# Optimization experiments

Hardware: AMD Instinct MI355X
Metric: run time of the kernel (lower is better)

The kernel has to match this reference:

```python
"""Two layers of a hybrid causal decoder trunk with parallel head groups (Hymba-style).

Each layer has three sandwich-normalised sub-layers (RMSNorm before and after, post-norm output added to the residual):
  1. token mixing: one combined input projection whose columns are split into three head groups
     A = RWKV-7 time mixing (6 heads x 64), B = forgetting attention / FoX (6 heads x 64),
     C = stick-breaking attention (4 heads x 64); group outputs are concatenated (width 1024) and
     passed through one output projection.
  2. cross-attention (4 heads) into 256 fixed memory tokens.
  3. dense SwiGLU FFN (hidden 2816).
No positional encoding: position enters only through the RWKV recurrence, FoX forget gates and stick-breaking.
RWKV-7 value residual: layer 0's RWKV value vectors are shared into later layers.

Inputs: x (BATCH, SEQ, D_MODEL) float32, mem (BATCH, 256, D_MODEL) float32, per-layer weights stacked on a leading DEPTH axis.
Output: (BATCH, SEQ, D_MODEL).
"""
import jax, jax.numpy as jnp
from jax import lax

D_MODEL = 1024
BATCH = 16
SEQ = 2048
DEPTH = 2

HEAD_DIM = 64
A_HEADS = 6
B_HEADS = 6
C_HEADS = 4
A_WIDTH = A_HEADS * HEAD_DIM
B_WIDTH = B_HEADS * HEAD_DIM
C_WIDTH = C_HEADS * HEAD_DIM
MIX_WIDTH = A_WIDTH + B_WIDTH + C_WIDTH
DECAY_LORA = 64
AAA_LORA = 64
GATE_LORA = 128
VRES_LORA = 32
A_COLS = 3 * A_WIDTH + DECAY_LORA + AAA_LORA + GATE_LORA
B_COLS = 3 * B_WIDTH + B_HEADS
C_COLS = 3 * C_WIDTH
IN_COLS = A_COLS + B_COLS + C_COLS
A_SPLITS = (A_WIDTH, 2 * A_WIDTH, 3 * A_WIDTH, 3 * A_WIDTH + DECAY_LORA, 3 * A_WIDTH + DECAY_LORA + AAA_LORA)
B_SPLITS = (B_WIDTH, 2 * B_WIDTH, 3 * B_WIDTH)
C_SPLITS = (C_WIDTH, 2 * C_WIDTH)
MEM_LEN = 256
MEM_HEADS = 4
MEM_HEAD_DIM = D_MODEL // MEM_HEADS
D_FF = -(-(8 * D_MODEL) // (3 * 256)) * 256
Q_BLOCK = 128
RMS_EPS = 1e-6
GN_EPS = 64e-5
ATTN_SCALE = HEAD_DIM ** -0.5
MEM_SCALE = MEM_HEAD_DIM ** -0.5


def _rmsnorm(x, g):
    xf = x.astype(jnp.float32)
    y = xf * lax.rsqrt(jnp.mean(xf * xf, axis=-1, keepdims=True) + RMS_EPS)
    return (y * g.astype(jnp.float32)).astype(x.dtype)


def _split_heads(z, n_heads):
    b, t, _ = z.shape
    return z.reshape(b, t, n_heads, -1).transpose(0, 2, 1, 3)


def _merge_heads(z):
    b, h, t, d = z.shape
    return z.transpose(0, 2, 1, 3).reshape(b, t, h * d)


def _query_blocks(z):
    b, h, t = z.shape[:3]
    z = z.reshape((b, h, t // Q_BLOCK, Q_BLOCK) + z.shape[3:])
    return jnp.moveaxis(z, 2, 0)


def _unblock(o):
    nb, b, h, q, d = o.shape
    return jnp.moveaxis(o, 0, 2).reshape(b, h, nb * q, d)


def _rwkv7_scan(r, w, k, v, a, b):
    """Generalised delta rule S_t = S_{t-1}(diag(w_t) + a_t b_t^T) + v_t k_t^T, y_t = S_t r_t.
    All inputs (B,T,H,N); S is (B,H,N_value,N_key)."""
    bsz, t, h, n = r.shape
    seq_first = lambda u: jnp.moveaxis(u.astype(jnp.float32), 1, 0)

    def step(S, inp):
        r_t, w_t, k_t, v_t, a_t, b_t = inp
        Sa = jnp.einsum('bhij,bhj->bhi', S, a_t)
        S = S * w_t[:, :, None, :] + Sa[..., None] * b_t[:, :, None, :] + v_t[..., None] * k_t[:, :, None, :]
        return S, jnp.einsum('bhij,bhj->bhi', S, r_t)

    S0 = jnp.zeros((bsz, h, n, n), jnp.float32)
    _, y = lax.scan(step, S0, (seq_first(r), seq_first(w), seq_first(k), seq_first(v), seq_first(a), seq_first(b)))
    return jnp.moveaxis(y, 0, 1)


def _rwkv7_mixer(z, mu, w0, w_up, a0, a_up, g_up, k_k, k_a, r_k, gn_g, gn_b, v_first, vres):
    z_prev = jnp.pad(z[:, :-1], ((0, 0), (1, 0), (0, 0)))
    z = z + (z_prev - z) * mu
    r, k, v, wd, ad, gd = jnp.split(z, A_SPLITS, axis=-1)
    w_log = -jax.nn.softplus(-(w0 + jnp.tanh(wd) @ w_up)) - 0.5
    decay = jnp.exp(-jnp.exp(w_log.astype(jnp.float32)))
    a = jax.nn.sigmoid(a0 + ad @ a_up)
    g = jax.nn.sigmoid(gd) @ g_up
    if vres is None:
        v_first = v
    else:
        v_bias, v_down, v_up = vres
        v = v + (v_first - v) * jax.nn.sigmoid(v_bias + (v @ v_down) @ v_up)
    bsz, t, _ = z.shape
    hs = lambda u: u.reshape(bsz, t, A_HEADS, HEAD_DIM)
    kk = hs(k * k_k).astype(jnp.float32)
    kk = kk * lax.rsqrt(jnp.maximum(jnp.sum(kk * kk, axis=-1, keepdims=True), 1e-24))
    k = k * (1.0 + (a - 1.0) * k_a)
    r4, k4, v4, a4 = hs(r), hs(k), hs(v), hs(a)
    y = _rwkv7_scan(r4, hs(decay), k4, v4, -kk, kk * a4.astype(jnp.float32))
    mean = jnp.mean(y, axis=-1, keepdims=True)
    var = jnp.mean(jnp.square(y - mean), axis=-1, keepdims=True)
    y = ((y - mean) * lax.rsqrt(var + GN_EPS)).reshape(bsz, t, A_WIDTH) * gn_g + gn_b
    bonus = (jnp.sum(r4 * k4 * r_k, axis=-1, keepdims=True) * v4).reshape(bsz, t, A_WIDTH)
    return (y.astype(z.dtype) + bonus) * g, v_first


def _fox_mixer(z, f_bias):
    q, k, v, fl = jnp.split(z, B_SPLITS, axis=-1)
    logf = jax.nn.log_sigmoid((fl + f_bias).astype(jnp.float32))
    c = jnp.cumsum(logf, axis=1).transpose(0, 2, 1)
    q, k, v = (_split_heads(u, B_HEADS) for u in (q, k, v))
    t = q.shape[2]
    k_pos = jnp.arange(t)

    def block(args):
        q_blk, c_blk, blk = args
        s = jnp.einsum('bhqd,bhkd->bhqk', q_blk, k).astype(jnp.float32) * ATTN_SCALE
        s = s + c_blk[..., None] - c[:, :, None, :]
        q_pos = blk * Q_BLOCK + jnp.arange(Q_BLOCK)
        s = jnp.where(k_pos[None, :] <= q_pos[:, None], s, -jnp.inf)
        p = jax.nn.softmax(s, axis=-1)
        return jnp.einsum('bhqk,bhkd->bhqd', p.astype(v.dtype), v)

    o = lax.map(block, (_query_blocks(q), _query_blocks(c), jnp.arange(t // Q_BLOCK)))
    return _merge_heads(_unblock(o))


def _stick_breaking_mixer(z):
    q, k, v = jnp.split(z, C_SPLITS, axis=-1)
    q, k, v = (_split_heads(u, C_HEADS) for u in (q, k, v))
    t = q.shape[2]
    k_pos = jnp.arange(t)

    def block(args):
        q_blk, blk = args
        logits = jnp.einsum('bhqd,bhkd->bhqk', q_blk, k).astype(jnp.float32) * ATTN_SCALE
        q_pos = blk * Q_BLOCK + jnp.arange(Q_BLOCK)
        mask = k_pos[None, :] < q_pos[:, None]
        log_rest = jnp.where(mask, jax.nn.log_sigmoid(-logits), 0.0)
        later = lax.cumsum(log_rest, axis=3, reverse=True) - log_rest
        att = jnp.where(mask, jnp.exp(jax.nn.log_sigmoid(logits) + later), 0.0)
        return jnp.einsum('bhqk,bhkd->bhqd', att.astype(v.dtype), v)

    o = lax.map(block, (_query_blocks(q), jnp.arange(t // Q_BLOCK)))
    return _merge_heads(_unblock(o))


def _memory_attention(h, mem_n, wq, wkv, wo):
    q = _split_heads(h @ wq, MEM_HEADS)
    mk, mv = jnp.split(mem_n @ wkv, 2, axis=-1)
    mk, mv = _split_heads(mk, MEM_HEADS), _split_heads(mv, MEM_HEADS)
    s = jnp.einsum('bhqd,bhkd->bhqk', q, mk).astype(jnp.float32) * MEM_SCALE
    p = jax.nn.softmax(s, axis=-1)
    o = jnp.einsum('bhqk,bhkd->bhqd', p.astype(mv.dtype), mv)
    return _merge_heads(o) @ wo


def setup_inputs(seed: int = 0) -> dict:
    key = jax.random.key(seed)
    keys = iter(jax.random.split(key, 48))
    nrm = lambda shape, scale: jax.random.normal(next(keys), shape, jnp.float32) * scale
    uni = lambda shape, lo, hi: jax.random.uniform(next(keys), shape, jnp.float32, lo, hi)
    gain = lambda shape: 1.0 + nrm(shape, 0.02)
    L, D = DEPTH, D_MODEL
    return {
        "x": nrm((BATCH, SEQ, D), 1.0),
        "mem": nrm((BATCH, MEM_LEN, D), 1.0),
        "norm_mix_pre": gain((L, D)),
        "norm_mix_post": gain((L, D)),
        "w_in": nrm((L, D, IN_COLS), D ** -0.5),
        "shift_mu": uni((L, A_COLS), 0.0, 1.0),
        "rwkv_w0": uni((L, A_WIDTH), -6.5, -1.0),
        "rwkv_w_up": nrm((L, DECAY_LORA, A_WIDTH), 0.1 * DECAY_LORA ** -0.5),
        "rwkv_a0": nrm((L, A_WIDTH), 0.1),
        "rwkv_a_up": nrm((L, AAA_LORA, A_WIDTH), 0.5 * AAA_LORA ** -0.5),
        "rwkv_g_up": nrm((L, GATE_LORA, A_WIDTH), GATE_LORA ** -0.5),
        "rwkv_k_k": 0.85 + nrm((L, A_WIDTH), 0.02),
        "rwkv_k_a": gain((L, A_WIDTH)),
        "rwkv_r_k": -0.04 + nrm((L, A_HEADS, HEAD_DIM), 0.02),
        "rwkv_gn_g": gain((L, A_WIDTH)),
        "rwkv_gn_b": nrm((L, A_WIDTH), 0.02),
        "vres_bias": 1.0 + nrm((L - 1, A_WIDTH), 0.1),
        "vres_down": nrm((L - 1, A_WIDTH, VRES_LORA), A_WIDTH ** -0.5),
        "vres_up": nrm((L - 1, VRES_LORA, A_WIDTH), 0.5 * VRES_LORA ** -0.5),
        "fox_f_bias": uni((L, B_HEADS), 1.0, 4.0),
        "w_out": nrm((L, MIX_WIDTH, D), MIX_WIDTH ** -0.5),
        "norm_mem_pre": gain((L, D)),
        "norm_mem_post": gain((L, D)),
        "norm_mem_kv": gain((L, D)),
        "mem_wq": nrm((L, D, D), D ** -0.5),
        "mem_wkv": nrm((L, D, 2 * D), D ** -0.5),
        "mem_wo": nrm((L, D, D), D ** -0.5),
        "norm_ffn_pre": gain((L, D)),
        "norm_ffn_post": gain((L, D)),
        "ffn_w_gu": nrm((L, D, 2 * D_FF), D ** -0.5),
        "ffn_w_down": nrm((L, D_FF, D), D_FF ** -0.5),
    }


def reference(x, mem, norm_mix_pre, norm_mix_post, w_in, shift_mu, rwkv_w0, rwkv_w_up, rwkv_a0, rwkv_a_up,
              rwkv_g_up, rwkv_k_k, rwkv_k_a, rwkv_r_k, rwkv_gn_g, rwkv_gn_b, vres_bias, vres_down, vres_up,
              fox_f_bias, w_out, norm_mem_pre, norm_mem_post, norm_mem_kv, mem_wq, mem_wkv, mem_wo,
              norm_ffn_pre, norm_ffn_post, ffn_w_gu, ffn_w_down):
    v_first = None
    for l in range(DEPTH):
        h = _rmsnorm(x, norm_mix_pre[l])
        z_a, z_b, z_c = jnp.split(h @ w_in[l], (A_COLS, A_COLS + B_COLS), axis=-1)
        vres = None if l == 0 else (vres_bias[l - 1], vres_down[l - 1], vres_up[l - 1])
        y_a, v_first = _rwkv7_mixer(z_a, shift_mu[l], rwkv_w0[l], rwkv_w_up[l], rwkv_a0[l], rwkv_a_up[l],
                                    rwkv_g_up[l], rwkv_k_k[l], rwkv_k_a[l], rwkv_r_k[l], rwkv_gn_g[l],
                                    rwkv_gn_b[l], v_first, vres)
        y_b = _fox_mixer(z_b, fox_f_bias[l])
        y_c = _stick_breaking_mixer(z_c)
        mixed = jnp.concatenate([y_a, y_b, y_c], axis=-1) @ w_out[l]
        x = x + _rmsnorm(mixed, norm_mix_post[l])
        h = _rmsnorm(x, norm_mem_pre[l])
        mem_n = _rmsnorm(mem, norm_mem_kv[l])
        x = x + _rmsnorm(_memory_attention(h, mem_n, mem_wq[l], mem_wkv[l], mem_wo[l]), norm_mem_post[l])
        h = _rmsnorm(x, norm_ffn_pre[l])
        gate, up = jnp.split(h @ ffn_w_gu[l], 2, axis=-1)
        x = x + _rmsnorm((jax.nn.silu(gate) * up) @ ffn_w_down[l], norm_ffn_post[l])
    return x
```

## Files before the change

kernel.hip:

```cpp
#include <hip/hip_runtime.h>
#include <hip/hip_cooperative_groups.h>
#include <cstdio>
#include <cstdint>
namespace cg = cooperative_groups;
__device__ __forceinline__ int fresh_tid() { int t = threadIdx.x; asm volatile("" : "+v"(t)); return t; }
__device__ __forceinline__ int fresh_s(int v) { asm volatile("" : "+s"(v)); return v; }
namespace pg8 {
#define PG8_LAS __attribute__((address_space(3)))
typedef unsigned short bf16_t;
typedef short bf16x8 __attribute__((ext_vector_type(8)));
typedef float f32x4 __attribute__((ext_vector_type(4)));
typedef unsigned u32x4 __attribute__((ext_vector_type(4)));
constexpr int BM = 256, BK = 64, HALF = 128, HTB = HALF * BK * 2  , STAGE_BYTES = 8 * HTB, NXCD = 8, WGM = 8;

__host__ __device__ __forceinline__ int lds_byte(int r, int c) { const int st = (r >> 4) * 2 + (c >> 5), rr = r & 15, cc = c & 31, ob = rr * 64 + cc * 2; return st * 1024 + (ob ^ (((ob >> 9) & 1) << 5)); }
__host__ __device__ __forceinline__ void stage_rc(int b, int& R, int& C) { const int st = b / 1024, sb = b % 1024, swz = sb ^ (((sb >> 9) & 1) << 5); R = (st >> 1) * 16 + swz / 64; C = (st & 1) * 32 + (swz % 64) / 2; }
__host__ __device__ __forceinline__ int perm32(int rho) { const int n = rho >> 4, i = rho & 15; return 8 * (i >> 2) + 4 * n + (i & 3); }

struct Unit { int pm, pn; };
struct Gemm { const bf16_t* A; const bf16_t* Bt; int M, N, K; int lda; int s1, d1, s2, d2; };

struct StaticOrder {
    int nM, nN, nwg, G, c;
    __host__ __device__ void init(int M, int N, int G_, int c_) { nM = M / BM; nN = N / BM; nwg = nM * nN; G = G_; c = c_; }
// ... 197 lines not shown
}

typedef unsigned short bf16_t;
typedef short bf16x8 __attribute__((ext_vector_type(8)));
typedef float f32x4 __attribute__((ext_vector_type(4)));
typedef unsigned u32x4 __attribute__((ext_vector_type(4)));
typedef unsigned u32x2 __attribute__((ext_vector_type(2)));

constexpr int NB = 16, T = 2048, D = 1024, M = NB * T;
constexpr int ZP = 3584;
constexpr int A_COLS = 1408, IN_COLS = 3334, DFF = 2816;
constexpr int MEMR = NB * 256;
constexpr float RMS_EPS = 1e-6f, GN_EPS = 64e-5f;
constexpr float LOG2E = 1.4426950408889634f;
constexpr size_t MiB = 1u << 20;
constexpr size_t WS_CTL = 0, WS_WIN = 1 * MiB, WS_WLORA = 8 * MiB, WS_WOUT = 10 * MiB, WS_WQ = 12 * MiB, WS_WKV = 14 * MiB, WS_WO = 18 * MiB, WS_WGU = 20 * MiB, WS_WDN = 31 * MiB,
                 WS_CBUF = 37 * MiB, WS_FL = 38 * MiB, WS_MKV = 40 * MiB, WS_VFIRST = 56 * MiB, WS_R3 = 80 * MiB, WS_R2 = 144 * MiB, WS_R1 = 240 * MiB, WS_MEMN = 464 * MiB, WS_VFIN = 472 * MiB, WS_GEND = 496 * MiB, WS_SCAL = 502 * MiB, WS_END = 505 * MiB;
constexpr int NTHREADS = 512, NWAVES = 8;
constexpr int LDS_BYTES = 147456;

struct Params { const float* in[31]; float* out; unsigned char* ws; int pad[2]; };

__device__ __forceinline__ float bf2f(bf16_t v) { return __uint_as_float((unsigned)v << 16); }
__device__ __forceinline__ unsigned f2bf(float f) { return pg8::cvt_pk_bf16(f, 0.f) & 0xffffu; }
__device__ __forceinline__ unsigned pk2(float lo, float hi) { return pg8::cvt_pk_bf16(lo, hi); }
__device__ __forceinline__ float lo16(unsigned w) { return __uint_as_float(w << 16); }
__device__ __forceinline__ float hi16(unsigned w) { return __uint_as_float(w & 0xffff0000u); }
#define WS_DPP(x, ctrl) ((x) + __int_as_float(__builtin_amdgcn_update_dpp(0, __float_as_int(x), (ctrl), 0xF, 0xF, true)))
__device__ __forceinline__ float wave_sum(float v) {
    v = WS_DPP(v, 0xB1); v = WS_DPP(v, 0x4E); v = WS_DPP(v, 0x141); v = WS_DPP(v, 0x140);
    const int iv = __float_as_int(v);
    return (__int_as_float(__builtin_amdgcn_readlane(iv, 0)) + __int_as_float(__builtin_amdgcn_readlane(iv, 16))) + (__int_as_float(__builtin_amdgcn_readlane(iv, 32)) + __int_as_float(__builtin_amdgcn_readlane(iv, 48)));
}
__device__ __forceinline__ float sigmoidf_(float x) { return __builtin_amdgcn_rcpf(1.0f + __expf(-x)); }
__device__ __forceinline__ float logsigmoidf_(float x) { return fminf(x, 0.f) - __logf(1.0f + __expf(-fabsf(x))); }

__device__ __forceinline__ int colmap(int mode, int n) {
    if (mode == 1) { if (n < 2560) return n; if (n < 3328) return n + 6; if (n < 3334) return n - 768; return -1; }
    if (mode == 2) { const int tile = n >> 8, w = n & 255; return w < 128 ? tile * 128 + w : DFF + tile * 128 + (w - 128); }
    return n;
}
__device__ __forceinline__ void transpose_item(const float* __restrict__ W, int Nsrc, int K, bf16_t* WT, int nblk, int mode, float* scr, int item, int lane) {
    const int kb = item / nblk, nb = item % nblk, k0 = 64 * kb, n0 = 32 * nb;
    const int src = colmap(mode, n0 + (lane & 31));
#pragma unroll 8
    for (int i = 0; i < 32; ++i) { const int kk = 2 * i + (lane >> 5); scr[kk * 33 + (lane & 31)] = src >= 0 ? W[(size_t)(k0 + kk) * Nsrc + src] : 0.f; }
    asm volatile("s_waitcnt lgkmcnt(0)" ::: "memory");
    const int c = lane & 7;
#pragma unroll
    for (int j = 0; j < 4; ++j) { const int n = (lane >> 3) + 8 * j; const float* s = scr + (8 * c) * 33 + n;
        u32x4 o; o.x = pk2(s[0 * 33], s[1 * 33]); o.y = pk2(s[2 * 33], s[3 * 33]); o.z = pk2(s[4 * 33], s[5 * 33]); o.w = pk2(s[6 * 33], s[7 * 33]);
        *(u32x4*)(WT + (size_t)(n0 + n) * K + k0 + 8 * c) = o; }
    asm volatile("s_waitcnt lgkmcnt(0)" ::: "memory");
}
__device__ __forceinline__ void convert_weights(const Params& p, int l, unsigned char* lds, int gw, int ngw, int lane, int wave) {
    unsigned char* ws = p.ws;
    float* scr = (float*)(lds + wave * 16384);
    constexpr int I_IN = 16 * (ZP / 32), I_SQ = 16 * 32, I_KV = 16 * 64, I_GU = 16 * (2 * DFF / 32), I_DN = (DFF / 64) * 32;
    constexpr int NITEMS = I_IN + 3 * I_SQ + I_KV + I_GU + I_DN;
    for (int it = gw; it < NITEMS; it += ngw) {
        int r = it;
        if (r < I_IN) { transpose_item(p.in[4] + (size_t)l * D * IN_COLS, IN_COLS, D, (bf16_t*)(ws + WS_WIN), ZP / 32, 1, scr, r, lane); continue; } r -= I_IN;
        if (r < I_SQ) { transpose_item(p.in[20] + (size_t)l * D * D, D, D, (bf16_t*)(ws + WS_WOUT), 32, 0, scr, r, lane); continue; } r -= I_SQ;
        if (r < I_SQ) { transpose_item(p.in[24] + (size_t)l * D * D, D, D, (bf16_t*)(ws + WS_WQ), 32, 0, scr, r, lane); continue; } r -= I_SQ;
        if (r < I_SQ) { transpose_item(p.in[26] + (size_t)l * D * D, D, D, (bf16_t*)(ws + WS_WO), 32, 0, scr, r, lane); continue; } r -= I_SQ;
        if (r < I_KV) { transpose_item(p.in[25] + (size_t)l * D * 2 * D, 2 * D, D, (bf16_t*)(ws + WS_WKV), 64, 0, scr, r, lane); continue; } r -= I_KV;
// ... 74 lines not shown

__device__ __forceinline__ void rwkv_pre(const Params& p, int l, int gw, int ngw, int lane) {
    const bf16_t* z = (const bf16_t*)(p.ws + WS_R1); bf16_t* lin = (bf16_t*)p.out; bf16_t* vfirst = (bf16_t*)(p.ws + WS_VFIRST);
    const float* mu = p.in[5] + (size_t)l * A_COLS; const int Kl = l ? 640 : 256;
    constexpr int NU = 4; const int nlanes = ngw * 64;
    for (int base = gw * 64 + lane; base < M * 80; base += NU * nlanes) {
        u32x4 zc[NU], zp[NU]; int tokv[NU], chv[NU]; bool okv[NU];
#pragma unroll
        for (int k = 0; k < NU; ++k) { const int idx = base + k * nlanes; okv[k] = idx < M * 80; const int id2 = okv[k] ? idx : base; tokv[k] = id2 / 80; chv[k] = id2 % 80;
            const int col = chv[k] < 48 ? 768 + 8 * chv[k] : 1152 + 8 * (chv[k] - 48);
            zc[k] = *(const u32x4*)(z + (size_t)tokv[k] * ZP + col);
            zp[k] = (u32x4){0u, 0u, 0u, 0u}; if ((tokv[k] % T) > 0) zp[k] = *(const u32x4*)(z + (size_t)(tokv[k] - 1) * ZP + col); }
#pragma unroll
        for (int k = 0; k < NU; ++k) { const int tok = tokv[k], ch = chv[k];
            const int col = ch < 48 ? 768 + 8 * ch : 1152 + 8 * (ch - 48);
            const f32x4 m0 = *(const f32x4*)(mu + col), m1 = *(const f32x4*)(mu + col + 4);
            float s[8];
            { const float c0 = lo16(zc[k].x), c1 = hi16(zc[k].x), c2 = lo16(zc[k].y), c3 = hi16(zc[k].y), c4 = lo16(zc[k].z), c5 = hi16(zc[k].z), c6 = lo16(zc[k].w), c7 = hi16(zc[k].w);
              s[0] = c0 + (lo16(zp[k].x) - c0) * m0.x; s[1] = c1 + (hi16(zp[k].x) - c1) * m0.y; s[2] = c2 + (lo16(zp[k].y) - c2) * m0.z; s[3] = c3 + (hi16(zp[k].y) - c3) * m0.w;
              s[4] = c4 + (lo16(zp[k].z) - c4) * m1.x; s[5] = c5 + (hi16(zp[k].z) - c5) * m1.y; s[6] = c6 + (lo16(zp[k].w) - c6) * m1.z; s[7] = c7 + (hi16(zp[k].w) - c7) * m1.w; }
            bf16_t* dst;
            if (ch < 48) { dst = (l == 0) ? vfirst + (size_t)tok * 384 + 8 * ch : lin + (size_t)tok * Kl + 256 + 8 * ch; }
            else { const int c2 = 8 * (ch - 48); dst = lin + (size_t)tok * Kl + c2;
                if (c2 < 64) {
#pragma unroll
                    for (int e = 0; e < 8; ++e) s[e] = 1.0f - 2.0f * __builtin_amdgcn_rcpf(__expf(2.0f * s[e]) + 1.0f);
                } else if (c2 >= 128) {
#pragma unroll
                    for (int e = 0; e < 8; ++e) s[e] = sigmoidf_(s[e]);
                } }
            u32x4 o; o.x = pk2(s[0], s[1]); o.y = pk2(s[2], s[3]); o.z = pk2(s[4], s[5]); o.w = pk2(s[6], s[7]);
            if (okv[k]) *(u32x4*)dst = o;
        }
    }
    if (gw < 96) {
        const int b = gw / 6, h = gw % 6; const float* fl = (const float*)(p.ws + WS_FL); float* cb = (float*)(p.ws + WS_CBUF) + (size_t)gw * T;
        const float fb = p.in[19][l * 6 + h]; float carry = 0.f;
        for (int i0 = 0; i0 < 32; i0 += 8) {
            float fv[8];
#pragma unroll
            for (int i = 0; i < 8; ++i) fv[i] = fl[(size_t)(b * T + 64 * (i0 + i) + lane) * 8 + h];
#pragma unroll
            for (int i = 0; i < 8; ++i) {
                float v = logsigmoidf_(fv[i] + fb);
#pragma unroll
                for (int o = 1; o < 64; o <<= 1) { const float u = __shfl_up(v, o); if (lane >= o) v += u; }
                v += carry; cb[64 * (i0 + i) + lane] = v * LOG2E; carry = __shfl(v, 63);
            }
        }
    }
}

typedef float f32x2 __attribute__((ext_vector_type(2)));
__device__ __forceinline__ void rwkv_prep2(const Params& p, int l, int gw, int ngw, int lane) {
    const bf16_t* z = (const bf16_t*)(p.ws + WS_R1); bf16_t* lo = (bf16_t*)(p.ws + WS_R2); const bf16_t* vfirst = (const bf16_t*)(p.ws + WS_VFIRST);
    bf16_t* rk = (bf16_t*)p.out; bf16_t* vfin = (bf16_t*)(p.ws + WS_VFIN); float* gend = (float*)(p.ws + WS_GEND); float* scal = (float*)(p.ws + WS_SCAL);
    const int Nl = l ? 1536 : 1280;
    for (int item = gw; item < NB * 256 * 6; item += ngw) {
        const int h = item % 6, bw = item / 6, b = bw >> 8, win = bw & 255; const int hj = h * 64 + lane;
        const float mu_r = p.in[5][l * A_COLS + hj], mu_k = p.in[5][l * A_COLS + 384 + hj], mu_v = p.in[5][l * A_COLS + 768 + hj];
        const float w0 = p.in[6][l * 384 + hj], a0 = p.in[8][l * 384 + hj], k_k = p.in[11][l * 384 + hj], k_a = p.in[12][l * 384 + hj], r_k = p.in[13][l * 384 + hj];
        const float vbias = l ? p.in[16][hj] : 0.f;
        const size_t tok0 = (size_t)b * T + 8 * win;
        float pr = 0.f, pk = 0.f, pv = 0.f;
        if (win > 0) { const bf16_t* zq = z + (tok0 - 1) * ZP; pr = bf2f(zq[hj]); pk = bf2f(zq[384 + hj]); pv = bf2f(zq[768 + hj]); }
        float zr[8], zk[8], zv[8], wl[8], al[8], vl[8], vf[8];
// ... 116 lines not shown
#undef SCAN_POST
    }
    __syncthreads();
}

template <int HD, int MODE>
__device__ __forceinline__ void attn_unit(unsigned char* ldsb, const bf16_t* Qg, int qpitch, const bf16_t* Kg, const bf16_t* Vg, int kvpitch, bf16_t* Og, int q0, int nkeys, const float* cseq, float scale,
                                          int tid, int lane, int wave, bool store) {
    constexpr int KP = (HD + 8) * 2;
    constexpr int VP = 72 * 2;
    constexpr int NCH = HD / 64;
    constexpr int NKB = HD / 32, NDT = HD / 16;
    unsigned char* Ks = ldsb; unsigned char* Vts = ldsb + 64 * KP; float* cs = (float*)(Vts + HD * VP);
    const int r16 = lane & 15, fq = lane >> 4;
    const int qrow = q0 + 16 * wave + r16;
    bf16x8 qf[NKB];
#pragma unroll
    for (int kb = 0; kb < NKB; ++kb) qf[kb] = *(const bf16x8*)(Qg + (size_t)qrow * qpitch + 32 * kb + 8 * fq);
    f32x4 o[NDT];
#pragma unroll
    for (int dt = 0; dt < NDT; ++dt) o[dt] = (f32x4){0.f, 0.f, 0.f, 0.f};
    float m_run = -INFINITY, l_part = 0.f, Rtot = 0.f;
    float cq = 0.f; if (MODE == 0) cq = cseq[qrow];
    const int ntiles = (MODE == 2) ? nkeys / 64 : (q0 + 128) / 64;
    u32x4 kreg[NCH], vreg[NCH]; float creg = 0.f;
#define ATT_ISSUE(tt_) do { const int k0_ = (tt_) * 64; \
        _Pragma("unroll") for (int it = 0; it < NCH; ++it) { const int ci = tid + 512 * it; const int row = ci / (HD / 8), ch = ci % (HD / 8); \
            kreg[it] = *(const u32x4*)(Kg + (size_t)(k0_ + row) * kvpitch + 8 * ch); \
            vreg[it] = *(const u32x4*)(Vg + (size_t)((tid >> 3) + 64 * it) * 256 + k0_ + 8 * (tid & 7)); } \
        if (MODE == 0 && tid < 64) creg = cseq[k0_ + tid]; } while (0)
    int t = (MODE == 1) ? ntiles - 1 : 0;
    ATT_ISSUE(t);
    for (int it_ = 0; it_ < ntiles; ++it_) {
        __syncthreads();
#pragma unroll
        for (int it = 0; it < NCH; ++it) { const int ci = tid + 512 * it; const int row = ci / (HD / 8), ch = ci % (HD / 8);
            *(u32x4*)(Ks + row * KP + ch * 16) = kreg[it];
            unsigned char* vp_ = Vts + ((tid >> 3) + 64 * it) * VP + (32 * ((tid & 7) >> 2) + 16 * (tid & 1) + 4 * ((tid >> 1) & 1)) * 2; const u32x4 v = vreg[it];
            *(u32x2*)vp_ = (u32x2){v.x, v.y}; *(u32x2*)(vp_ + 16) = (u32x2){v.z, v.w}; }
        if (MODE == 0 && tid < 64) cs[tid] = creg;
        __syncthreads();
        const int k0 = t * 64;
        const int tn = (MODE == 1) ? t - 1 : t + 1;
        if (it_ + 1 < ntiles) ATT_ISSUE(tn);
        f32x4 s[4];
#pragma unroll
        for (int j = 0; j < 4; ++j) { s[j] = (f32x4){0.f, 0.f, 0.f, 0.f};
#pragma unroll
            for (int kb = 0; kb < NKB; ++kb) { const bf16x8 a = *(const bf16x8*)(Ks + (16 * j + r16) * KP + (32 * kb + 8 * fq) * 2); s[j] = __builtin_amdgcn_mfma_f32_16x16x32_bf16(a, qf[kb], s[j], 0, 0, 0); } }
        if (MODE == 0 || MODE == 2) {
            float tmax = -INFINITY;
#pragma unroll
            for (int j = 0; j < 4; ++j) {
                f32x4 ck = (f32x4){0.f, 0.f, 0.f, 0.f}; if (MODE == 0) ck = *(const f32x4*)(cs + 16 * j + 4 * fq);
#pragma unroll
                for (int i = 0; i < 4; ++i) { float v = s[j][i] * scale; if (MODE == 0) { v += (cq - ck[i]) * LOG2E; if (k0 + 16 * j + 4 * fq + i > qrow) v = -INFINITY; } s[j][i] = v; tmax = fmaxf(tmax, v); } }
            tmax = fmaxf(tmax, __shfl_xor(tmax, 16)); tmax = fmaxf(tmax, __shfl_xor(tmax, 32));
            const float mnew = fmaxf(m_run, tmax); const float alpha = __builtin_amdgcn_exp2f(m_run - mnew); m_run = mnew;
            float ps = 0.f;
#pragma unroll
            for (int j = 0; j < 4; ++j)
#pragma unroll
                for (int i = 0; i < 4; ++i) { const float pv = __builtin_amdgcn_exp2f(s[j][i] - mnew); s[j][i] = pv; ps += pv; }
            l_part = l_part * alpha + ps;
#pragma unroll
            for (int dt = 0; dt < NDT; ++dt) o[dt] = o[dt] * alpha;
        } else {
            float lr[4][4], ls[4][4], g[4];
#pragma unroll
            for (int j = 0; j < 4; ++j) { g[j] = 0.f;
#pragma unroll
                for (int i = 0; i < 4; ++i) { const float lg = s[j][i] * scale; const float lsg = logsigmoidf_(lg); const bool valid = (k0 + 16 * j + 4 * fq + i) < qrow;
                    ls[j][i] = lsg; lr[j][i] = valid ? lsg - lg : 0.f; g[j] += lr[j][i]; } }
            float suffix = Rtot;
// ... 2 lines not shown
                const float ga = g[j], gb = __shfl_xor(ga, 16), gc = __shfl_xor(ga, 32), gd = __shfl_xor(ga, 48);
                const float within = (fq == 0) ? (gb + gc + gd) : (fq == 1) ? (gc + gd) : (fq == 2) ? gb : 0.f;
                float run = suffix + within;
#pragma unroll
                for (int i = 3; i >= 0; --i) { const bool valid = (k0 + 16 * j + 4 * fq + i) < qrow; s[j][i] = valid ? __expf(ls[j][i] + run) : 0.f; run += lr[j][i]; }
                suffix += (ga + gb) + (gc + gd);
            }
            Rtot = suffix;
        }
        bf16x8 pf[2];
#pragma unroll
        for (int kvb = 0; kvb < 2; ++kvb) { u32x4 w; w.x = pk2(s[2 * kvb][0], s[2 * kvb][1]); w.y = pk2(s[2 * kvb][2], s[2 * kvb][3]); w.z = pk2(s[2 * kvb + 1][0], s[2 * kvb + 1][1]); w.w = pk2(s[2 * kvb + 1][2], s[2 * kvb + 1][3]);
            pf[kvb] = __builtin_bit_cast(bf16x8, w); }
#pragma unroll
        for (int dt = 0; dt < NDT; ++dt)
#pragma unroll
            for (int kvb = 0; kvb < 2; ++kvb) { const bf16x8 a = *(const bf16x8*)(Vts + (16 * dt + r16) * VP + (32 * kvb + 8 * fq) * 2); o[dt] = __builtin_amdgcn_mfma_f32_16x16x32_bf16(a, pf[kvb], o[dt], 0, 0, 0); }
        if (MODE == 1) { if (__syncthreads_and(Rtot < -105.0f)) break; }
        t = tn;
    }
    float inv = 1.0f;
    if (MODE != 1) { float lt = l_part; lt += __shfl_xor(lt, 16); lt += __shfl_xor(lt, 32); inv = 1.0f / lt; }
#pragma unroll
    for (int dt = 0; dt < NDT; ++dt) { const f32x4 v = o[dt] * inv; u32x2 w; w.x = pk2(v.x, v.y); w.y = pk2(v.z, v.w);
        if (store) *(u32x2*)(Og + (size_t)qrow * qpitch + 16 * dt + 4 * fq) = w; }
    __syncthreads();
#undef ATT_ISSUE
}

typedef float f32x16 __attribute__((ext_vector_type(16)));
__device__ __forceinline__ int crow_(int r, int hi) { return (r & 3) + 8 * (r >> 2) + 4 * hi; }
template <int MODE>
__device__ __forceinline__ void attn64_unit(unsigned char* ldsb, const bf16_t* Qg, const bf16_t* Kg, const bf16_t* Vg, int pitch, bf16_t* Og, int q0, const float* cseq, float scale,
                                            int tid, int lane, int wave, bool store) {
    constexpr int KP = 144, VP = 144, BUF = 64 * KP + 64 * VP + 256;
    const int r32 = lane & 31, hi = lane >> 5;
    const int qrow = q0 + 32 * wave + r32;
    bf16x8 qf[4];
#pragma unroll
    for (int ks = 0; ks < 4; ++ks) qf[ks] = *(const bf16x8*)(Qg + (size_t)qrow * pitch + 16 * ks + 8 * hi);
    f32x16 o0, o1;
#pragma unroll
    for (int r = 0; r < 16; ++r) { o0[r] = 0.f; o1[r] = 0.f; }
    float m_run = -INFINITY, l_part = 0.f, Rtot = 0.f;
    float cq = 0.f; if (MODE == 0) cq = cseq[qrow];
    const int ntiles = (q0 + 256) / 64;
    const int qlo = q0 + 32 * wave;
    u32x4 kreg, vreg; float creg = 0.f;
    const int krow = tid >> 3, kch = tid & 7, vrow = tid & 63, vch = tid >> 6;
    const int vperm = (vrow & 0x33) | ((vrow & 4) << 1) | ((vrow & 8) >> 1);
#define A64_ISSUE(tt_) do { const int k0_ = (tt_) * 64; \
        kreg = *(const u32x4*)(Kg + (size_t)(k0_ + krow) * pitch + 8 * kch); vreg = *(const u32x4*)(Vg + (size_t)(k0_ + vrow) * pitch + 8 * vch); \
        if (MODE == 0 && tid < 64) creg = cseq[k0_ + tid]; } while (0)
#define A64_STORE(b_) do { unsigned char* B_ = ldsb + (b_) * BUF; *(u32x4*)(B_ + krow * KP + kch * 16) = kreg; \
        bf16_t* vd = (bf16_t*)(B_ + 64 * KP + (8 * vch) * VP + vperm * 2); const u32x4 v = vreg; \
        vd[0 * 72] = (bf16_t)(v.x & 0xffffu); vd[1 * 72] = (bf16_t)(v.x >> 16); vd[2 * 72] = (bf16_t)(v.y & 0xffffu); vd[3 * 72] = (bf16_t)(v.y >> 16); \
        vd[4 * 72] = (bf16_t)(v.z & 0xffffu); vd[5 * 72] = (bf16_t)(v.z >> 16); vd[6 * 72] = (bf16_t)(v.w & 0xffffu); vd[7 * 72] = (bf16_t)(v.w >> 16); \
        if (MODE == 0 && tid < 64) ((float*)(B_ + 64 * KP + 64 * VP))[tid] = creg; } while (0)
    int t = (MODE == 1) ? ntiles - 1 : 0;
    const int dt_ = (MODE == 1) ? -1 : 1;
    A64_ISSUE(t);
    A64_STORE(0);
    if (ntiles > 1) A64_ISSUE(t + dt_);
    __syncthreads();
    for (int it_ = 0; it_ < ntiles; ++it_) {
        const unsigned char* Bc = ldsb + (it_ & 1) * BUF; const unsigned char* Ks = Bc; const unsigned char* Vts = Bc + 64 * KP; const float* cs = (const float*)(Bc + 64 * KP + 64 * VP);
        if (it_ + 1 < ntiles) A64_STORE((it_ + 1) & 1);
        if (it_ + 2 < ntiles) A64_ISSUE(t + 2 * dt_);
        const int k0 = t * 64;
        if (k0 <= qlo + 31) {
            f32x16 p0, p1;
#pragma unroll
            for (int r = 0; r < 16; ++r) { p0[r] = 0.f; p1[r] = 0.f; }
#pragma unroll
            for (int ks = 0; ks < 4; ++ks) {
                const bf16x8 a0 = *(const bf16x8*)(Ks + r32 * KP + (16 * ks + 8 * hi) * 2), a1 = *(const bf16x8*)(Ks + (32 + r32) * KP + (16 * ks + 8 * hi) * 2);
                p0 = __builtin_amdgcn_mfma_f32_32x32x16_bf16(a0, qf[ks], p0, 0, 0, 0); p1 = __builtin_amdgcn_mfma_f32_32x32x16_bf16(a1, qf[ks], p1, 0, 0, 0); }
            const bool diag = (k0 + 63 >= qlo);
            if (MODE == 0) {
#pragma unroll
                for (int g = 0; g < 4; ++g) { const f32x4 c0 = *(const f32x4*)(cs + 8 * g + 4 * hi), c1 = *(const f32x4*)(cs + 32 + 8 * g + 4 * hi);
#pragma unroll
                    for (int i = 0; i < 4; ++i) { p0[4 * g + i] = __builtin_fmaf(p0[4 * g + i], scale, cq - c0[i]); p1[4 * g + i] = __builtin_fmaf(p1[4 * g + i], scale, cq - c1[i]); } }
                if (diag) {
#pragma unroll
                    for (int r = 0; r < 16; ++r) { const int kv = k0 + crow_(r, hi); if (kv > qrow) p0[r] = -INFINITY; if (kv + 32 > qrow) p1[r] = -INFINITY; }
                }
                float tmax = fmaxf(p0[0], p1[0]);
#pragma unroll
                for (int r = 1; r < 16; ++r) tmax = fmaxf(tmax, fmaxf(p0[r], p1[r]));
                tmax = fmaxf(tmax, __shfl_xor(tmax, 32));
                const float mnew = fmaxf(m_run, tmax); const float alpha = __builtin_amdgcn_exp2f(m_run - mnew); m_run = mnew;
                float ps = 0.f;
#pragma unroll
                for (int r = 0; r < 16; ++r) { p0[r] = __builtin_amdgcn_exp2f(p0[r] - mnew); p1[r] = __builtin_amdgcn_exp2f(p1[r] - mnew); ps += p0[r] + p1[r]; }
                l_part = l_part * alpha + ps;
                o0 = o0 * alpha; o1 = o1 * alpha;
            } else {
                float G[8]; f32x16 l0, l1;
#pragma unroll
                for (int r = 0; r < 16; ++r) { l0[r] = p0[r] * scale; l1[r] = p1[r] * scale; p0[r] = logsigmoidf_(l0[r]); p1[r] = logsigmoidf_(l1[r]);
                    const int kv = k0 + crow_(r, hi); l0[r] = (kv < qrow) ? p0[r] - l0[r] : 0.f; l1[r] = (kv + 32 < qrow) ? p1[r] - l1[r] : 0.f; }
#pragma unroll
                for (int g = 0; g < 4; ++g) { G[g] = (l0[4 * g] + l0[4 * g + 1]) + (l0[4 * g + 2] + l0[4 * g + 3]); G[4 + g] = (l1[4 * g] + l1[4 * g + 1]) + (l1[4 * g + 2] + l1[4 * g + 3]); }
                float suffix = Rtot;
#pragma unroll
                for (int th = 1; th >= 0; --th)
#pragma unroll
                    for (int g = 3; g >= 0; --g) { const float mine = G[th * 4 + g]; const float other = __shfl_xor(mine, 32);
                        float run = suffix + (hi == 0 ? other : 0.f);
#pragma unroll
                        for (int i = 3; i >= 0; --i) { const int r = 4 * g + i; const bool valid = (k0 + 32 * th + crow_(r, hi)) < qrow;
                            const float lsg = th ? p1[r] : p0[r]; const float lrr = th ? l1[r] : l0[r];
                            const float att = valid ? __expf(lsg + run) : 0.f; run += lrr; if (th) p1[r] = att; else p0[r] = att; }
                        suffix += mine + other; }
                Rtot = suffix;
            }
            bf16x8 pf[4];
#pragma unroll
            for (int s = 0; s < 4; ++s) { u32x4 w;
                if (s < 2) { const int b8 = 8 * s; w.x = pg8::cvt_pk_bf16(p0[b8], p0[b8 + 1]); w.y = pg8::cvt_pk_bf16(p0[b8 + 2], p0[b8 + 3]); w.z = pg8::cvt_pk_bf16(p0[b8 + 4], p0[b8 + 5]); w.w = pg8::cvt_pk_bf16(p0[b8 + 6], p0[b8 + 7]); }
                else { const int b8 = 8 * (s - 2); w.x = pg8::cvt_pk_bf16(p1[b8], p1[b8 + 1]); w.y = pg8::cvt_pk_bf16(p1[b8 + 2], p1[b8 + 3]); w.z = pg8::cvt_pk_bf16(p1[b8 + 4], p1[b8 + 5]); w.w = pg8::cvt_pk_bf16(p1[b8 + 6], p1[b8 + 7]); }
                pf[s] = __builtin_bit_cast(bf16x8, w); }
#pragma unroll
            for (int s = 0; s < 4; ++s) {
                const bf16x8 v0 = *(const bf16x8*)(Vts + r32 * VP + (16 * s + 8 * hi) * 2), v1 = *(const bf16x8*)(Vts + (32 + r32) * VP + (16 * s + 8 * hi) * 2);
                o0 = __builtin_amdgcn_mfma_f32_32x32x16_bf16(v0, pf[s], o0, 0, 0, 0); o1 = __builtin_amdgcn_mfma_f32_32x32x16_bf16(v1, pf[s], o1, 0, 0, 0); }
        }
        if (MODE == 1) { if (__syncthreads_and(Rtot < -105.0f)) break; } else __syncthreads();
        t += dt_;
    }
    float inv = 1.0f;
    if (MODE == 0) { float lt = l_part; lt += __shfl_xor(lt, 32); inv = 1.0f / lt; }
#pragma unroll
    for (int g = 0; g < 4; ++g) {
        u32x2 w0, w1; w0.x = pg8::cvt_pk_bf16(o0[4 * g] * inv, o0[4 * g + 1] * inv); w0.y = pg8::cvt_pk_bf16(o0[4 * g + 2] * inv, o0[4 * g + 3] * inv);
        w1.x = pg8::cvt_pk_bf16(o1[4 * g] * inv, o1[4 * g + 1] * inv); w1.y = pg8::cvt_pk_bf16(o1[4 * g + 2] * inv, o1[4 * g + 3] * inv);
        if (store) { *(u32x2*)(Og + (size_t)qrow * pitch + 8 * g + 4 * hi) = w0; *(u32x2*)(Og + (size_t)qrow * pitch + 32 + 8 * g + 4 * hi) = w1; } }
    __syncthreads();
#undef A64_ISSUE
#undef A64_STORE
}

#define GAS __attribute__((address_space(1)))
#define LAS __attribute__((address_space(3)))
#define RLX_AGENT __ATOMIC_RELAXED, __HIP_MEMORY_SCOPE_AGENT
#define XB_TMO      128
#define XB_XCNT(j)  (256  + 64 * (j))
#define XB_XSUB(j)  (1280 + 64 * (j))
#define XB_XGEN(j)  (2304 + 64 * (j))
#define XB_TOP      3328
#define XB_TOPGEN   3392
#define XCD_BAR_WORDS 3456
#define XB_SPIN_CAP (1u << 18)

__device__ __forceinline__ unsigned xb_ld(unsigned* p)              { return __hip_atomic_load(p, __ATOMIC_RELAXED, __HIP_MEMORY_SCOPE_AGENT); }
__device__ __forceinline__ unsigned xb_add(unsigned* p, unsigned v) { return __hip_atomic_fetch_add(p, v, __ATOMIC_RELAXED, __HIP_MEMORY_SCOPE_AGENT); }
__device__ __forceinline__ unsigned xb_xcc_id() { return (unsigned)__builtin_amdgcn_s_getreg((3 << 11) | 20) & 0xFu; }
#define XB_SPIN(cond, bar) do { unsigned _sp = 0; while (cond) { __builtin_amdgcn_s_sleep(1); \
    if ((++_sp & 255u) == 0u) { if (xb_ld(&(bar)[XB_TMO])) break; if (_sp > XB_SPIN_CAP) { atomicAdd(&(bar)[XB_TMO], 1u); break; } } } } while (0)

struct XcdBarrier {
    unsigned* bar; unsigned x;
// ... 97 lines not shown
        { FRESH(); pg8::Gemm g{MEMN, (const bf16_t*)(ws + WS_WKV) + (size_t)D * D, MEMR, D, D, D, NOSEG}; pg8::StaticOrder S; S.init(MEMR, D, G, (bx + G - 64) % G);
          pg8::EpiVT E{(bf16_t*)p.out + (size_t)32 * 1024 * 1024};
          GEMM_REP pg8::gemm_phase<pg8::EpiVT, pg8::StaticOrder, true, true>(ldsl, g, S, E); }
        GSYNC();
#ifdef PROBE_DUP_PRE
        { FRESH(); rwkv_pre(p, l, gw, ngw, lane); }
#endif
        { FRESH(); rwkv_pre(p, l, gw, ngw, lane); }
        GSYNC();
        { FRESH(); const int Kl = l ? 640 : 256, Nl = l ? 1536 : 1280;
          pg8::Gemm g{R3, (const bf16_t*)(ws + WS_WLORA), M, Nl, Kl, Kl, NOSEG}; pg8::StaticOrder S; S.init(M, Nl, G, bx);
          pg8::EpiBf16 E{R2, Nl, nullptr, 0};
          GEMM_REP pg8::gemm_phase<pg8::EpiBf16, pg8::StaticOrder, true, true>(ldsl, g, S, E); }
        GSYNC();
#ifdef PROBE_DUP_PREP2
        { FRESH(); rwkv_prep2(p, l, gw, ngw, lane); }
#endif
        { FRESH(); rwkv_prep2(p, l, gw, ngw, lane); }
        GSYNC();
#ifdef PROBE_DUP_SCAN
        { FRESH(); if (bx < 96) scan_unit(p, l, bx, lds, tid, lane, wave, p.pad[0] != 0); }
#endif
        { FRESH(); if (bx < 96) scan_unit(p, l, bx, lds, tid, lane, wave, true); }
#ifdef PROBE_DUP_ATT
        { FRESH(); unsigned* ctl = (unsigned*)(ws + WS_CTL);
        for (;;) {
            if (tid == 0) s_unit = (int)atomicAdd(&ctl[64 * (3 + l)], 1u);
            __syncthreads();
            const int u = s_unit;
            __syncthreads();
            if (u >= 768 + 512) break;
            if (u < 768) { const int qb = 7 - u / 96, bh = u % 96, b = bh / 6, h = bh % 6;
                bf16_t* base = R1 + (size_t)b * T * ZP + 1408 + h * 64;
                attn64_unit<0>(lds, base, base + 384, base + 768, ZP, base, qb * 256, (const float*)(ws + WS_CBUF) + (size_t)bh * T, 0.125f * LOG2E, tid, lane, wave, p.pad[0] != 0);
            } else { const int u2 = u - 768; const int qb = 7 - u2 / 64, bh = u2 % 64, b = bh / 4, h = bh % 4;
                bf16_t* base = R1 + (size_t)b * T * ZP + 2560 + h * 64;
                attn64_unit<1>(lds, base, base + 256, base + 512, ZP, base, qb * 256, nullptr, 0.125f, tid, lane, wave, p.pad[0] != 0);
            }
        } }
#endif
        { FRESH(); unsigned* ctl = (unsigned*)(ws + WS_CTL);
        for (;;) {
            if (tid == 0) s_unit = (int)atomicAdd(&ctl[64 * (1 + l)], 1u);
            __syncthreads();
            const int u = s_unit;
            __syncthreads();
            if (u >= 768 + 512) break;
            if (u < 768) { const int qb = 7 - u / 96, bh = u % 96, b = bh / 6, h = bh % 6;
                bf16_t* base = R1 + (size_t)b * T * ZP + 1408 + h * 64;
                attn64_unit<0>(lds, base, base + 384, base + 768, ZP, base, qb * 256, (const float*)(ws + WS_CBUF) + (size_t)bh * T, 0.125f * LOG2E, tid, lane, wave, true);
            } else { const int u2 = u - 768; const int qb = 7 - u2 / 64, bh = u2 % 64, b = bh / 4, h = bh % 4;
                bf16_t* base = R1 + (size_t)b * T * ZP + 2560 + h * 64;
                attn64_unit<1>(lds, base, base + 256, base + 512, ZP, base, qb * 256, nullptr, 0.125f, tid, lane, wave, true);
            }
        } }
        GSYNC();
        { FRESH(); pg8::Gemm g{R1, (const bf16_t*)(ws + WS_WOUT), M, D, D, ZP, 6, 2048, 12, 1536}; pg8::StaticOrder S; S.init(M, D, G, bx);
          pg8::EpiBf16 E{R2, D, nullptr, 0};
          GEMM_REP pg8::gemm_phase<pg8::EpiBf16, pg8::StaticOrder, true, true>(ldsl, g, S, E); }
        GSYNC();
        { FRESH(); norm_rows<true, true>(gw, ngw, lane, M, XB, R2, p.in[3] + l * D, XB, p.in[21] + l * D, R3); }
        GSYNC();
        { FRESH(); pg8::Gemm g{R3, (const bf16_t*)(ws + WS_WQ), M, D, D, D, NOSEG}; pg8::StaticOrder S; S.init(M, D, G, bx);
          pg8::EpiBf16 E{R1, D, nullptr, 0};
          GEMM_REP pg8::gemm_phase<pg8::EpiBf16, pg8::StaticOrder, true, true>(ldsl, g, S, E); }
        GSYNC();
#ifdef PROBE_DUP_MEM
        { FRESH();
        for (int u = bx; u < 1024; u += G) { const int qb = u & 15, bh = u >> 4, b = bh >> 2, hh = bh & 3;
            bf16_t* qbase = R1 + (size_t)b * T * D + hh * 256; const bf16_t* kbase = MKV + (size_t)b * 256 * (2 * D) + hh * 256;
            attn_unit<256, 2>(lds, qbase, D, kbase, (const bf16_t*)p.out + (size_t)32 * 1024 * 1024 + (size_t)bh * 65536, 2 * D, qbase, qb * 128, 256, nullptr, 0.0625f * LOG2E, tid, lane, wave, p.pad[0] != 0); } }
#endif
        { FRESH();
        for (int u = bx; u < 1024; u += G) { const int qb = u & 15, bh = u >> 4, b = bh >> 2, hh = bh & 3;
            bf16_t* qbase = R1 + (size_t)b * T * D + hh * 256; const bf16_t* kbase = MKV + (size_t)b * 256 * (2 * D) + hh * 256;
            attn_unit<256, 2>(lds, qbase, D, kbase, (const bf16_t*)p.out + (size_t)32 * 1024 * 1024 + (size_t)bh * 65536, 2 * D, qbase, qb * 128, 256, nullptr, 0.0625f * LOG2E, tid, lane, wave, true); } }
        GSYNC();
        { FRESH(); pg8::Gemm g{R1, (const bf16_t*)(ws + WS_WO), M, D, D, D, NOSEG}; pg8::StaticOrder S; S.init(M, D, G, bx);
          pg8::EpiBf16 E{R2, D, nullptr, 0};
          GEMM_REP pg8::gemm_phase<pg8::EpiBf16, pg8::StaticOrder, true, true>(ldsl, g, S, E); }
        GSYNC();
        { FRESH(); norm_rows<true, true>(gw, ngw, lane, M, XB, R2, p.in[22] + l * D, XB, p.in[27] + l * D, R3); }
        GSYNC();
// ... 43 lines not shown
```

Before: 3.840 ms.

## Add bound-based early exit for FoX attention and reverse key traversal

Precomputes per-64-key-tile maximum key norms for the FoX heads and uses a Cauchy-Schwarz bound with the cumulative forget-gate decay to stop scanning older key tiles once their contribution is negligible. Tiles whose scores fall far below the running max skip the PV MFMA. FoX attention now walks keys from newest to oldest with a restructured double-buffered prefetch, and votes for exit through LDS. Barriers are replaced by an explicit lgkmcnt wait plus s_barrier. This adds a prepass over the keys and approximates the output by dropping terms below a threshold, which is a numerical-tolerance risk.

```diff
diff --git a/kernel.hip b/kernel.hip
--- a/kernel.hip
+++ b/kernel.hip
@@ -253,6 +253,7 @@
     const int iv = __float_as_int(v);
     return (__int_as_float(__builtin_amdgcn_readlane(iv, 0)) + __int_as_float(__builtin_amdgcn_readlane(iv, 16))) + (__int_as_float(__builtin_amdgcn_readlane(iv, 32)) + __int_as_float(__builtin_amdgcn_readlane(iv, 48)));
 }
+#define BAR_LGKM() asm volatile("s_waitcnt lgkmcnt(0)\n\ts_barrier" ::: "memory")
 __device__ __forceinline__ float sigmoidf_(float x) { return __builtin_amdgcn_rcpf(1.0f + __expf(-x)); }
 __device__ __forceinline__ float logsigmoidf_(float x) { return fminf(x, 0.f) - __logf(1.0f + __expf(-fabsf(x))); }
 
@@ -393,6 +394,17 @@
             u32x4 o; o.x = pk2(s[0], s[1]); o.y = pk2(s[2], s[3]); o.z = pk2(s[4], s[5]); o.w = pk2(s[6], s[7]);
             if (okv[k]) *(u32x4*)dst = o;
         }
+    }
+    {
+        float* ktmax = (float*)(p.ws + 512 * 1024);
+        for (int item = gw; item < 96 * 32; item += ngw) { const int bh = item >> 5, tile = item & 31, b = bh / 6, h = bh % 6;
+            const bf16_t* kp = z + ((size_t)b * T + tile * 64 + lane) * ZP + 1792 + h * 64; float ss = 0.f;
+#pragma unroll
+            for (int c8 = 0; c8 < 8; ++c8) { const u32x4 w = *(const u32x4*)(kp + 8 * c8); const float a0 = lo16(w.x), a1 = hi16(w.x), a2 = lo16(w.y), a3 = hi16(w.y), a4 = lo16(w.z), a5 = hi16(w.z), a6 = lo16(w.w), a7 = hi16(w.w);
+                ss += (a0 * a0 + a1 * a1) + (a2 * a2 + a3 * a3) + (a4 * a4 + a5 * a5) + (a6 * a6 + a7 * a7); }
+#pragma unroll
+            for (int o = 1; o < 64; o <<= 1) ss = fmaxf(ss, __shfl_xor(ss, o));
+            if (lane == 0) ktmax[item] = sqrtf(ss); }
     }
     if (gw < 96) {
         const int b = gw / 6, h = gw % 6; const float* fl = (const float*)(p.ws + WS_FL); float* cb = (float*)(p.ws + WS_CBUF) + (size_t)gw * T;
@@ -575,14 +587,14 @@
     int t = (MODE == 1) ? ntiles - 1 : 0;
     ATT_ISSUE(t);
     for (int it_ = 0; it_ < ntiles; ++it_) {
-        __syncthreads();
+        BAR_LGKM();
 #pragma unroll
         for (int it = 0; it < NCH; ++it) { const int ci = tid + 512 * it; const int row = ci / (HD / 8), ch = ci % (HD / 8);
             *(u32x4*)(Ks + row * KP + ch * 16) = kreg[it];
             unsigned char* vp_ = Vts + ((tid >> 3) + 64 * it) * VP + (32 * ((tid & 7) >> 2) + 16 * (tid & 1) + 4 * ((tid >> 1) & 1)) * 2; const u32x4 v = vreg[it];
             *(u32x2*)vp_ = (u32x2){v.x, v.y}; *(u32x2*)(vp_ + 16) = (u32x2){v.z, v.w}; }
         if (MODE == 0 && tid < 64) cs[tid] = creg;
-        __syncthreads();
+        BAR_LGKM();
         const int k0 = t * 64;
         const int tn = (MODE == 1) ? t - 1 : t + 1;
         if (it_ + 1 < ntiles) ATT_ISSUE(tn);
@@ -651,7 +663,7 @@
 __device__ __forceinline__ int crow_(int r, int hi) { return (r & 3) + 8 * (r >> 2) + 4 * hi; }
 template <int MODE>
 __device__ __forceinline__ void attn64_unit(unsigned char* ldsb, const bf16_t* Qg, const bf16_t* Kg, const bf16_t* Vg, int pitch, bf16_t* Og, int q0, const float* cseq, float scale,
-                                            int tid, int lane, int wave, bool store) {
+                                            int tid, int lane, int wave, bool store, const float* ktmax = nullptr) {
     constexpr int KP = 144, VP = 144, BUF = 64 * KP + 64 * VP + 256;
     const int r32 = lane & 31, hi = lane >> 5;
     const int qrow = q0 + 32 * wave + r32;
@@ -663,29 +675,48 @@
     for (int r = 0; r < 16; ++r) { o0[r] = 0.f; o1[r] = 0.f; }
     float m_run = -INFINITY, l_part = 0.f, Rtot = 0.f;
     float cq = 0.f; if (MODE == 0) cq = cseq[qrow];
+    float qs = 0.f;
+    float* pmx = (float*)(ldsb + 2 * BUF);
+    if (MODE == 0) {
+        float ss = 0.f;
+#pragma unroll
+        for (int ks = 0; ks < 4; ++ks)
+#pragma unroll
+            for (int e = 0; e < 8; ++e) { const float v = __uint_as_float((unsigned)(unsigned short)qf[ks][e] << 16); ss += v * v; }
+        ss += __shfl_xor(ss, 32); qs = sqrtf(ss) * scale * 1.01f;
+        if (tid < 64) { float v = tid < 32 ? ktmax[tid] : 0.f;
+#pragma unroll
+            for (int o = 1; o < 32; o <<= 1) { const float u = __shfl_up(v, o); if ((tid & 31) >= o) v = fmaxf(v, u); }
+            if (tid < 32) { pmx[tid] = v * 1.01f; pmx[64 + tid] = tid ? cseq[64 * tid - 1] : 0.f; } }
+    }
     const int ntiles = (q0 + 256) / 64;
     const int qlo = q0 + 32 * wave;
-    u32x4 kreg, vreg; float creg = 0.f;
+    u32x4 kregA = (u32x4){0u, 0u, 0u, 0u}, vregA = kregA, kregB = kregA, vregB = kregA; float cregA = 0.f, cregB = 0.f;
     const int krow = tid >> 3, kch = tid & 7, vrow = tid & 63, vch = tid >> 6;
     const int vperm = (vrow & 0x33) | ((vrow & 4) << 1) | ((vrow & 8) >> 1);
-#define A64_ISSUE(tt_) do { const int k0_ = (tt_) * 64; \
-        kreg = *(const u32x4*)(Kg + (size_t)(k0_ + krow) * pitch + 8 * kch); vreg = *(const u32x4*)(Vg + (size_t)(k0_ + vrow) * pitch + 8 * vch); \
-        if (MODE == 0 && tid < 64) creg = cseq[k0_ + tid]; } while (0)
-#define A64_STORE(b_) do { unsigned char* B_ = ldsb + (b_) * BUF; *(u32x4*)(B_ + krow * KP + kch * 16) = kreg; \
-        bf16_t* vd = (bf16_t*)(B_ + 64 * KP + (8 * vch) * VP + vperm * 2); const u32x4 v = vreg; \
+#define A64_ISSUE(S, tt_) do { const int k0_ = (tt_) * 64; \
+        kreg##S = *(const u32x4*)(Kg + (size_t)(k0_ + krow) * pitch + 8 * kch); vreg##S = *(const u32x4*)(Vg + (size_t)(k0_ + vrow) * pitch + 8 * vch); \
+        if (MODE == 0 && tid < 64) creg##S = cseq[k0_ + tid]; } while (0)
+#define A64_STORE(S, b_) do { unsigned char* B_ = ldsb + (b_) * BUF; *(u32x4*)(B_ + krow * KP + kch * 16) = kreg##S; \
+        bf16_t* vd = (bf16_t*)(B_ + 64 * KP + (8 * vch) * VP + vperm * 2); const u32x4 v = vreg##S; \
         vd[0 * 72] = (bf16_t)(v.x & 0xffffu); vd[1 * 72] = (bf16_t)(v.x >> 16); vd[2 * 72] = (bf16_t)(v.y & 0xffffu); vd[3 * 72] = (bf16_t)(v.y >> 16); \
         vd[4 * 72] = (bf16_t)(v.z & 0xffffu); vd[5 * 72] = (bf16_t)(v.z >> 16); vd[6 * 72] = (bf16_t)(v.w & 0xffffu); vd[7 * 72] = (bf16_t)(v.w >> 16); \
-        if (MODE == 0 && tid < 64) ((float*)(B_ + 64 * KP + 64 * VP))[tid] = creg; } while (0)
-    int t = (MODE == 1) ? ntiles - 1 : 0;
-    const int dt_ = (MODE == 1) ? -1 : 1;
-    A64_ISSUE(t);
-    A64_STORE(0);
-    if (ntiles > 1) A64_ISSUE(t + dt_);
-    __syncthreads();
-    for (int it_ = 0; it_ < ntiles; ++it_) {
-        const unsigned char* Bc = ldsb + (it_ & 1) * BUF; const unsigned char* Ks = Bc; const unsigned char* Vts = Bc + 64 * KP; const float* cs = (const float*)(Bc + 64 * KP + 64 * VP);
-        if (it_ + 1 < ntiles) A64_STORE((it_ + 1) & 1);
-        if (it_ + 2 < ntiles) A64_ISSUE(t + 2 * dt_);
+        if (MODE == 0 && tid < 64) ((float*)(B_ + 64 * KP + 64 * VP))[tid] = creg##S; } while (0)
+    int t = ntiles - 1;
+    const int dt_ = -1;
+    A64_ISSUE(A, t);
+    A64_ISSUE(B, t + dt_);
+    A64_STORE(A, 0);
+    A64_ISSUE(A, t + 2 * dt_);
+    int* vt = (int*)(ldsb + 2 * BUF + 512);
+    BAR_LGKM();
+    bool leave = false;
+    for (int it0 = 0; it0 < ntiles && !leave; it0 += 2) {
+#pragma unroll
+    for (int half = 0; half < 2; ++half) { const int it_ = it0 + half;
+        const unsigned char* Bc = ldsb + half * BUF; const unsigned char* Ks = Bc; const unsigned char* Vts = Bc + 64 * KP; const float* cs = (const float*)(Bc + 64 * KP + 64 * VP);
+        { const int tn3 = (t - 3 > 0) ? t - 3 : 0;
+          if (half) { A64_STORE(A, 0); A64_ISSUE(A, tn3); } else { A64_STORE(B, 1); A64_ISSUE(B, tn3); } }
         const int k0 = t * 64;
         if (k0 <= qlo + 31) {
             f32x16 p0, p1;
@@ -696,6 +727,7 @@
                 const bf16x8 a0 = *(const bf16x8*)(Ks + r32 * KP + (16 * ks + 8 * hi) * 2), a1 = *(const bf16x8*)(Ks + (32 + r32) * KP + (16 * ks + 8 * hi) * 2);
                 p0 = __builtin_amdgcn_mfma_f32_32x32x16_bf16(a0, qf[ks], p0, 0, 0, 0); p1 = __builtin_amdgcn_mfma_f32_32x32x16_bf16(a1, qf[ks], p1, 0, 0, 0); }
             const bool diag = (k0 + 63 >= qlo);
+            bool skip_pv = false;
             if (MODE == 0) {
 #pragma unroll
                 for (int g = 0; g < 4; ++g) { const f32x4 c0 = *(const f32x4*)(cs + 8 * g + 4 * hi), c1 = *(const f32x4*)(cs + 32 + 8 * g + 4 * hi);
@@ -709,12 +741,15 @@
 #pragma unroll
                 for (int r = 1; r < 16; ++r) tmax = fmaxf(tmax, fmaxf(p0[r], p1[r]));
                 tmax = fmaxf(tmax, __shfl_xor(tmax, 32));
-                const float mnew = fmaxf(m_run, tmax); const float alpha = __builtin_amdgcn_exp2f(m_run - mnew); m_run = mnew;
-                float ps = 0.f;
-#pragma unroll
-                for (int r = 0; r < 16; ++r) { p0[r] = __builtin_amdgcn_exp2f(p0[r] - mnew); p1[r] = __builtin_amdgcn_exp2f(p1[r] - mnew); ps += p0[r] + p1[r]; }
-                l_part = l_part * alpha + ps;
-                o0 = o0 * alpha; o1 = o1 * alpha;
+                skip_pv = __all(tmax < m_run - 40.0f);
+                if (!skip_pv) {
+                    const float mnew = fmaxf(m_run, tmax); const float mref = (mnew == -INFINITY) ? 0.f : mnew; const float alpha = __builtin_amdgcn_exp2f(m_run - mref); m_run = mnew;
+                    float ps = 0.f;
+#pragma unroll
+                    for (int r = 0; r < 16; ++r) { p0[r] = __builtin_amdgcn_exp2f(p0[r] - mref); p1[r] = __builtin_amdgcn_exp2f(p1[r] - mref); ps += p0[r] + p1[r]; }
+                    l_part = l_part * alpha + ps;
+                    o0 = o0 * alpha; o1 = o1 * alpha;
+                }
             } else {
                 float G[8]; f32x16 l0, l1;
 #pragma unroll
@@ -735,6 +770,7 @@
                         suffix += mine + other; }
                 Rtot = suffix;
             }
+            if (!skip_pv) {
             bf16x8 pf[4];
 #pragma unroll
             for (int s = 0; s < 4; ++s) { u32x4 w;
@@ -745,9 +781,18 @@
             for (int s = 0; s < 4; ++s) {
                 const bf16x8 v0 = *(const bf16x8*)(Vts + r32 * VP + (16 * s + 8 * hi) * 2), v1 = *(const bf16x8*)(Vts + (32 + r32) * VP + (16 * s + 8 * hi) * 2);
                 o0 = __builtin_amdgcn_mfma_f32_32x32x16_bf16(v0, pf[s], o0, 0, 0, 0); o1 = __builtin_amdgcn_mfma_f32_32x32x16_bf16(v1, pf[s], o1, 0, 0, 0); }
-        }
-        if (MODE == 1) { if (__syncthreads_and(Rtot < -105.0f)) break; } else __syncthreads();
+            }
+        }
+        bool done = false;
+        if (MODE == 1) done = Rtot < -105.0f;
+        else if (t > 0) {
+            const float bnd = qs * pmx[t - 1] + (cq - pmx[64 + t]); done = bnd < m_run - 40.0f; }
+        { const int wall = __all(done) ? 1 : 0; if (lane == 0) vt[(it_ & 1) * 8 + wave] = wall;
+          BAR_LGKM();
+          const int* vv = vt + (it_ & 1) * 8; const int all8 = (vv[0] & vv[1]) & (vv[2] & vv[3]) & (vv[4] & vv[5]) & (vv[6] & vv[7]);
+          if (all8) { leave = true; break; } }
         t += dt_;
+    }
     }
     float inv = 1.0f;
     if (MODE == 0) { float lt = l_part; lt += __shfl_xor(lt, 32); inv = 1.0f / lt; }
@@ -911,7 +956,7 @@
             if (u >= 768 + 512) break;
             if (u < 768) { const int qb = 7 - u / 96, bh = u % 96, b = bh / 6, h = bh % 6;
                 bf16_t* base = R1 + (size_t)b * T * ZP + 1408 + h * 64;
-                attn64_unit<0>(lds, base, base + 384, base + 768, ZP, base, qb * 256, (const float*)(ws + WS_CBUF) + (size_t)bh * T, 0.125f * LOG2E, tid, lane, wave, p.pad[0] != 0);
+                attn64_unit<0>(lds, base, base + 384, base + 768, ZP, base, qb * 256, (const float*)(ws + WS_CBUF) + (size_t)bh * T, 0.125f * LOG2E, tid, lane, wave, p.pad[0] != 0, (const float*)(ws + 512 * 1024) + bh * 32);
             } else { const int u2 = u - 768; const int qb = 7 - u2 / 64, bh = u2 % 64, b = bh / 4, h = bh % 4;
                 bf16_t* base = R1 + (size_t)b * T * ZP + 2560 + h * 64;
                 attn64_unit<1>(lds, base, base + 256, base + 512, ZP, base, qb * 256, nullptr, 0.125f, tid, lane, wave, p.pad[0] != 0);
@@ -927,7 +972,7 @@
             if (u >= 768 + 512) break;
             if (u < 768) { const int qb = 7 - u / 96, bh = u % 96, b = bh / 6, h = bh % 6;
                 bf16_t* base = R1 + (size_t)b * T * ZP + 1408 + h * 64;
-                attn64_unit<0>(lds, base, base + 384, base + 768, ZP, base, qb * 256, (const float*)(ws + WS_CBUF) + (size_t)bh * T, 0.125f * LOG2E, tid, lane, wave, true);
+                attn64_unit<0>(lds, base, base + 384, base + 768, ZP, base, qb * 256, (const float*)(ws + WS_CBUF) + (size_t)bh * T, 0.125f * LOG2E, tid, lane, wave, true, (const float*)(ws + 512 * 1024) + bh * 32);
             } else { const int u2 = u - 768; const int qb = 7 - u2 / 64, bh = u2 % 64, b = bh / 4, h = bh % 4;
                 bf16_t* base = R1 + (size_t)b * T * ZP + 2560 + h * 64;
                 attn64_unit<1>(lds, base, base + 256, base + 512, ZP, base, qb * 256, nullptr, 0.125f, tid, lane, wave, true);
```

Result: no change. 3.769 ms (-1.9%).
